# Performance work log

Hardware: AMD Instinct MI355X
Metric: run time of the kernel (lower is better)

## Reference

```python
import math
import jax, jax.numpy as jnp
from jax import lax

D_MODEL = 2048
BATCH = 2
SEQ = 4096
DEPTH = 2

GRID_W = 64
CTX_LEN = 256
N_MIXERS = 2
N_MLA_LAYERS = (DEPTH + N_MIXERS - 1) // N_MIXERS
N_HYENA_LAYERS = DEPTH // N_MIXERS
NORM_EPS = 1e-6
MLA_HEADS = 16
MLA_Q_RANK = 512
MLA_KV_RANK = 256
MLA_NOPE_DIM = 128
MLA_ROPE_DIM = 64
MLA_V_DIM = 128
MLA_IN_DIM = MLA_Q_RANK + MLA_KV_RANK + MLA_ROPE_DIM
ROPE_THETA = 10000.0
Q_BLOCK = 128
HYENA_ORDER = 2
HYENA_SHORT = 3
HYENA_BANDS = 16
HYENA_EMB = 1 + 2 * HYENA_BANDS
HYENA_FILTER_WIDTH = 64
HYENA_TARGET = 1e-2
HYENA_FAST_PCT = 0.3
HYENA_SLOW_PCT = 1.5
N_EXPERTS = 16
EC_CAPACITY_FACTOR = 2
EXPERT_FF = 1024


F32 = jnp.float32


def rmsnorm(x, g):
    x32 = x.astype(F32)
    y = x32 * lax.rsqrt(jnp.mean(x32 * x32, axis=-1, keepdims=True) + NORM_EPS)
    return (y * g.astype(F32)).astype(x.dtype)


def ada_modulation(cvec, w, b):
    m = jax.nn.silu(cvec) @ w + b
    return m.reshape(cvec.shape[0], 6, D_MODEL)


def modulate(h, shift, scale):
    return h * (1 + scale[:, None, :]) + shift[:, None, :]


def axial_rope_tables(rows):
    row = jnp.broadcast_to(jnp.arange(rows)[:, None], (rows, GRID_W)).reshape(-1).astype(F32)
    col = jnp.broadcast_to(jnp.arange(GRID_W)[None, :], (rows, GRID_W)).reshape(-1).astype(F32)
    n_freq = MLA_ROPE_DIM // 4
    inv = ROPE_THETA ** (-jnp.arange(n_freq, dtype=F32) / n_freq)
    ang = jnp.concatenate([row[:, None] * inv, col[:, None] * inv], axis=-1)
    return jnp.cos(ang), jnp.sin(ang)


def apply_rope(x, cos, sin):
    half = MLA_ROPE_DIM // 2
    x32 = x.astype(F32)
    x1, x2 = x32[..., :half], x32[..., half:]
    out = jnp.concatenate([x1 * cos - x2 * sin, x2 * cos + x1 * sin], axis=-1)
    return out.astype(x.dtype)


def mla_latents(h, w_in, g_q, g_kv, w_uq, w_ukv, with_queries):
    B, L, _ = h.shape
    if with_queries:
        proj = h @ w_in
        cq, rest = proj[..., :MLA_Q_RANK], proj[..., MLA_Q_RANK:]
    else:
        rest = h @ w_in[:, MLA_Q_RANK:]
    ckv, k_rope = rest[..., :MLA_KV_RANK], rest[..., MLA_KV_RANK:]
    kv = (rmsnorm(ckv, g_kv) @ w_ukv).reshape(B, L, MLA_HEADS, MLA_NOPE_DIM + MLA_V_DIM)
    k_nope, v = kv[..., :MLA_NOPE_DIM], kv[..., MLA_NOPE_DIM:]
    if with_queries:
        q = (rmsnorm(cq, g_q) @ w_uq).reshape(B, L, MLA_HEADS, MLA_NOPE_DIM + MLA_ROPE_DIM)
        return k_nope, k_rope, v, q[..., :MLA_NOPE_DIM], q[..., MLA_NOPE_DIM:]
    return k_nope, k_rope, v


def block_attention(q_nope, q_rope, k_nope, k_rope, v):
    B, L = q_nope.shape[:2]
    nb = L // Q_BLOCK
    scale = (MLA_NOPE_DIM + MLA_ROPE_DIM) ** -0.5

    def split(t):
        return jnp.moveaxis(t.reshape((B, nb, Q_BLOCK) + t.shape[2:]), 1, 0)

    def one_block(args):
        qn, qr = args
        s = jnp.einsum('bqhd,bkhd->bhqk', qn, k_nope) + jnp.einsum('bqhr,bkr->bhqk', qr, k_rope)
        p = jax.nn.softmax(s.astype(F32) * scale, axis=-1).astype(v.dtype)
        return jnp.einsum('bhqk,bkhd->bqhd', p, v)

    o = lax.map(one_block, (split(q_nope), split(q_rope)))
    return jnp.moveaxis(o, 0, 1).reshape(B, L, MLA_HEADS * MLA_V_DIM)


def mla_mixer(h, h_c, rows, ctx_out, w_in, g_q, g_kv, w_uq, w_ukv, w_o):
    cos, sin = axial_rope_tables(rows)
    kn, kr, v, qn, qr = mla_latents(h, w_in, g_q, g_kv, w_uq, w_ukv, True)
    qr = apply_rope(qr, cos[:, None, :], sin[:, None, :])
    kr = apply_rope(kr, cos, sin)
    ctx_side = mla_latents(h_c, w_in, g_q, g_kv, w_uq, w_ukv, ctx_out)
    kn_c, kr_c, v_c = ctx_side[0], ctx_side[1], ctx_side[2]
    o = block_attention(qn, qr,
                        jnp.concatenate([kn, kn_c], axis=1),
                        jnp.concatenate([kr, kr_c], axis=1),
                        jnp.concatenate([v, v_c], axis=1))
    y = o @ w_o
    y_c = None
    if ctx_out:
        y_c = block_attention(ctx_side[3], ctx_side[4], kn_c, kr_c, v_c) @ w_o
    return y, y_c


def hyena_filters(L, w1, b1, w2, b2, w3, b3, freq):
    t = jnp.arange(L, dtype=F32) / L
    w = 2 * math.pi * jnp.arange(L, dtype=F32) / L
    bands = jnp.linspace(1e-4, HYENA_BANDS - 1, HYENA_BANDS, dtype=F32)
    ang = w[:, None] * bands[None, :]
    z = jnp.concatenate([t[:, None], jnp.cos(ang), -jnp.sin(ang)], axis=-1)
    fr = freq.astype(F32)
    a = jnp.sin(fr * (z @ w1.astype(F32) + b1.astype(F32)))
    a = jnp.sin(fr * (a @ w2.astype(F32) + b2.astype(F32)))
    hf = (a @ w3.astype(F32) + b3.astype(F32)).reshape(L, HYENA_ORDER, 2, D_MODEL)
    max_decay = math.log(HYENA_TARGET) / HYENA_FAST_PCT
    min_decay = math.log(HYENA_TARGET) / HYENA_SLOW_PCT
    deltas = jnp.linspace(min_decay, max_decay, D_MODEL, dtype=F32)
    hf = hf * jnp.exp(-t[:, None] * jnp.abs(deltas))[:, None, None, :]
    fwd = hf[:, :, 0]
    bwd = hf[1:, :, 1][::-1]
    k2 = jnp.concatenate([fwd, jnp.zeros((1, HYENA_ORDER, D_MODEL), F32), bwd], axis=0)
    k2 = k2 * lax.rsqrt(jnp.sum(k2 * k2, axis=0, keepdims=True) + NORM_EPS)
    return jnp.fft.rfft(k2, axis=0)


def short_conv(u, w, b):
    L = u.shape[1]
    up = jnp.pad(u, ((0, 0), (1, 1), (0, 0)))
    return up[:, :L] * w[0] + up[:, 1:L + 1] * w[1] + up[:, 2:] * w[2] + b


def long_conv(z, kf, skip):
    L = z.shape[1]
    z32 = z.astype(F32)
    zf = jnp.fft.rfft(z32, n=2 * L, axis=1)
    y = jnp.fft.irfft(zf * kf[None], n=2 * L, axis=1)[:, :L]
    return (y + skip.astype(F32) * z32).astype(z.dtype)


def hyena_mixer(h, w_in, conv_w, conv_b, f_w1, f_b1, f_w2, f_b2, f_w3, f_b3, f_freq, skip, w_out):
    L = h.shape[1]
    u = short_conv(h @ w_in, conv_w, conv_b)
    v, x1, x2 = u[..., :D_MODEL], u[..., D_MODEL:2 * D_MODEL], u[..., 2 * D_MODEL:]
    kf = hyena_filters(L, f_w1, f_b1, f_w2, f_b2, f_w3, f_b3, f_freq)
    z = x1 * long_conv(v, kf[:, 0], skip[0])
    z = x2 * long_conv(z, kf[:, 1], skip[1])
    return z @ w_out


def expert_choice_ffn(h, w_router, w_gate, w_up, w_down):
    B, T, D = h.shape
    cap = EC_CAPACITY_FACTOR * T // N_EXPERTS
    aff = jax.nn.softmax((h @ w_router).astype(F32), axis=-1)
    g, idx = lax.top_k(jnp.swapaxes(aff, 1, 2), cap)
    xg = jax.vmap(lambda hb, ib: hb[ib])(h, idx)
    a = jnp.einsum('becd,edf->becf', xg, w_gate)
    u = jnp.einsum('becd,edf->becf', xg, w_up)
    y = jnp.einsum('becf,efd->becd', jax.nn.silu(a) * u, w_down) * g[..., None].astype(h.dtype)
    return jax.vmap(lambda ib, yb: jnp.zeros((T, D), h.dtype).at[ib.reshape(-1)].add(yb.reshape(-1, D)))(idx, y)


def setup_inputs(seed: int = 0) -> dict:
    key = jax.random.key(seed)
    ks = jax.random.split(key, 32)
    D, E, F = D_MODEL, N_EXPERTS, EXPERT_FF
    nm, nh = N_MLA_LAYERS, N_HYENA_LAYERS

    def nrm(k, shape, scale):
        return jax.random.normal(k, shape, F32) * scale

    return {
        'x': nrm(ks[0], (BATCH, SEQ, D), 1.0),
        'c': nrm(ks[1], (BATCH, D), 1.0),
        'ctx': nrm(ks[2], (BATCH, CTX_LEN, D), 1.0),
        'c_ctx': nrm(ks[3], (D,), 1.0),
        'ada_w': nrm(ks[4], (DEPTH, D, 6 * D), 0.5 * D ** -0.5),
        'ada_b': nrm(ks[5], (DEPTH, 6 * D), 0.01),
        'norm_g': 1.0 + nrm(ks[6], (DEPTH, 2, D), 0.01),
        'final_g': 1.0 + nrm(ks[7], (D,), 0.01),
        'mla_w_in': nrm(ks[8], (nm, D, MLA_IN_DIM), D ** -0.5),
        'mla_g_q': 1.0 + nrm(ks[9], (nm, MLA_Q_RANK), 0.01),
        'mla_g_kv': 1.0 + nrm(ks[10], (nm, MLA_KV_RANK), 0.01),
        'mla_w_uq': nrm(ks[11], (nm, MLA_Q_RANK, MLA_HEADS * (MLA_NOPE_DIM + MLA_ROPE_DIM)), MLA_Q_RANK ** -0.5),
        'mla_w_ukv': nrm(ks[12], (nm, MLA_KV_RANK, MLA_HEADS * (MLA_NOPE_DIM + MLA_V_DIM)), MLA_KV_RANK ** -0.5),
        'mla_w_o': nrm(ks[13], (nm, MLA_HEADS * MLA_V_DIM, D), (MLA_HEADS * MLA_V_DIM) ** -0.5),
        'hy_w_in': nrm(ks[14], (nh, D, 3 * D), D ** -0.5),
        'hy_conv_w': nrm(ks[15], (nh, HYENA_SHORT, 3 * D), 0.6),
        'hy_conv_b': nrm(ks[16], (nh, 3 * D), 0.01),
        'hy_f_w1': nrm(ks[17], (nh, HYENA_EMB, HYENA_FILTER_WIDTH), HYENA_EMB ** -0.5),
        'hy_f_b1': nrm(ks[18], (nh, HYENA_FILTER_WIDTH), 0.1),
        'hy_f_w2': nrm(ks[19], (nh, HYENA_FILTER_WIDTH, HYENA_FILTER_WIDTH), HYENA_FILTER_WIDTH ** -0.5),
        'hy_f_b2': nrm(ks[20], (nh, HYENA_FILTER_WIDTH), 0.1),
        'hy_f_w3': nrm(ks[21], (nh, HYENA_FILTER_WIDTH, HYENA_ORDER * 2 * D), HYENA_FILTER_WIDTH ** -0.5),
        'hy_f_b3': nrm(ks[22], (nh, HYENA_ORDER * 2 * D), 0.01),
        'hy_f_freq': 1.0 + nrm(ks[23], (nh, HYENA_FILTER_WIDTH), 0.1),
        'hy_skip': nrm(ks[24], (nh, HYENA_ORDER, D), 0.5),
        'hy_w_out': nrm(ks[25], (nh, D, D), D ** -0.5),
        'moe_w_router': nrm(ks[26], (DEPTH, D, E), D ** -0.5),
        'moe_w_gate': nrm(ks[27], (DEPTH, E, D, F), D ** -0.5),
        'moe_w_up': nrm(ks[28], (DEPTH, E, D, F), D ** -0.5),
        'moe_w_down': nrm(ks[29], (DEPTH, E, F, D), F ** -0.5),
    }


def reference(x, c, ctx, c_ctx, ada_w, ada_b, norm_g, final_g,
              mla_w_in, mla_g_q, mla_g_kv, mla_w_uq, mla_w_ukv, mla_w_o,
              hy_w_in, hy_conv_w, hy_conv_b, hy_f_w1, hy_f_b1, hy_f_w2, hy_f_b2,
              hy_f_w3, hy_f_b3, hy_f_freq, hy_skip, hy_w_out,
              moe_w_router, moe_w_gate, moe_w_up, moe_w_down):
    ROWS = x.shape[1] // GRID_W
    for i in range(DEPTH):
        kind = i % N_MIXERS
        m = i // N_MIXERS
        ctx_out = any(j % N_MIXERS == 0 for j in range(i + 1, DEPTH))
        ctx_in = ctx_out or kind == 0
        mod = ada_modulation(c, ada_w[i], ada_b[i])
        h = modulate(rmsnorm(x, norm_g[i, 0]), mod[:, 0], mod[:, 1])
        h_c, mod_c = None, None
        if ctx_in:
            mod_c = ada_modulation(c_ctx[None], ada_w[i], ada_b[i])
            h_c = modulate(rmsnorm(ctx, norm_g[i, 0]), mod_c[:, 0], mod_c[:, 1])
        if kind == 0:
            y, y_c = mla_mixer(h, h_c, ROWS, ctx_out, mla_w_in[m], mla_g_q[m], mla_g_kv[m],
                               mla_w_uq[m], mla_w_ukv[m], mla_w_o[m])
        else:
            hp = (hy_w_in[m], hy_conv_w[m], hy_conv_b[m], hy_f_w1[m], hy_f_b1[m], hy_f_w2[m],
                  hy_f_b2[m], hy_f_w3[m], hy_f_b3[m], hy_f_freq[m], hy_skip[m], hy_w_out[m])
            y = hyena_mixer(h, *hp)
            y_c = hyena_mixer(h_c, *hp) if ctx_out else None
        x = x + mod[:, 2][:, None, :] * y
# ... rest of the reference not shown
```

## Files before the change

### kernel.hip

```cpp
#include <hip/hip_runtime.h>
#include <cstdio>
#include <cstdint>
namespace pg8 {
#define PG8_LAS __attribute__((address_space(3)))
typedef unsigned short bf16_t;
typedef short bf16x8 __attribute__((ext_vector_type(8)));
typedef float f32x4 __attribute__((ext_vector_type(4)));
typedef unsigned u32x4 __attribute__((ext_vector_type(4)));
constexpr int BM = 256, BK = 64, HALF = 128, HTB = HALF * BK * 2  , STAGE_BYTES = 8 * HTB, NXCD = 8, WGM = 8;

__host__ __device__ __forceinline__ int lds_byte(int r, int c) { const int st = (r >> 4) * 2 + (c >> 5), rr = r & 15, cc = c & 31, ob = rr * 64 + cc * 2; return st * 1024 + (ob ^ (((ob >> 9) & 1) << 5)); }
__host__ __device__ __forceinline__ void stage_rc(int b, int& R, int& C) { const int st = b / 1024, sb = b % 1024, swz = sb ^ (((sb >> 9) & 1) << 5); R = (st >> 1) * 16 + swz / 64; C = (st & 1) * 32 + (swz % 64) / 2; }
__host__ __device__ __forceinline__ int perm32(int rho) { const int n = rho >> 4, i = rho & 15; return 8 * (i >> 2) + 4 * n + (i & 3); }

struct Unit { int pm, pn; };
struct Gemm { const bf16_t* A; const bf16_t* Bt; int M, N, K; };

struct StaticOrder {
    int nM, nN, nwg, G, c;
    __host__ __device__ void init(int M, int N, int G_, int c_) { nM = M / BM; nN = N / BM; nwg = nM * nN; G = G_; c = c_; }
    __host__ __device__ bool next(int i, Unit& u) const {
        const long L = (long)i * G + c; if (L >= nwg) return false;
        int wgid = (int)L; { const int q = nwg / NXCD, r = nwg % NXCD, xcd = wgid % NXCD, off = wgid / NXCD; wgid = (xcd < r ? xcd * (q + 1) : r * (q + 1) + (xcd - r) * q) + off; }
        const int nig = WGM * nN, gid = wgid / nig, fm = gid * WGM, gsz = (nM - fm) < WGM ? (nM - fm) : WGM;
// ... 491 lines not shown
        bf16* a2s = WSP(bf16, WS_A2S); bf16* a2rs = WSP(bf16, WS_A2RS);
        const int lp = F.tid >> 6, j = F.tid & 63;
        for (int un = F.vcu; un < SEQ / 8; un += F.G) {
            const int l = un * 8 + lp;
            const float t = (float)l / (float)SEQ, w = 6.283185307179586f * (float)l / (float)SEQ;
            float pre = b1[j] + t * w1[j];
#pragma unroll
            for (int i = 0; i < 16; ++i) { const float band = 1e-4f + (float)i * ((15.0f - 1e-4f) / 15.0f); const float ang = w * band;
                pre += cosf(ang) * w1[(1 + i) * 64 + j] - sinf(ang) * w1[(17 + i) * 64 + j]; }
            const float f = fr[j];
            __syncthreads();
            h1s[lp * 64 + j] = sinf(f * pre);
            __syncthreads();
            float p2 = b2[j];
#pragma unroll 8
            for (int i = 0; i < 64; ++i) p2 += h1s[lp * 64 + i] * w2[i * 64 + j];
            const float a = sinf(f * p2);
            const unsigned hi = pk2(a, 0.f) & 0xffffu; const unsigned lo = pk2(a - bf_lo(hi), 0.f) & 0xffffu;
            bf16* r0 = a2s + (size_t)l * 256; r0[j] = (bf16)hi; r0[64 + j] = (bf16)hi; r0[128 + j] = (bf16)lo; r0[192 + j] = 0;
            bf16* r1 = a2rs + (size_t)((SEQ - l) & (SEQ - 1)) * 256;
            if (l >= 1) { r1[j] = (bf16)hi; r1[64 + j] = (bf16)hi; r1[128 + j] = (bf16)lo; r1[192 + j] = 0; } else { r1[j] = 0; r1[64 + j] = 0; r1[128 + j] = 0; r1[192 + j] = 0; }
        }
        const float* w3 = arg_in(21); bf16* w3s = WSP(bf16, WS_W3S);
        for (int r = F.vcu * 512 + F.tid; r < 8192; r += F.G * 512) {
            const int dir = r >> 12, o = (r >> 11) & 1, d = r & 2047; const float* src = w3 + o * 4096 + dir * 2048 + d; bf16* dst = w3s + (size_t)r * 256;
#pragma unroll 4
            for (int j8 = 0; j8 < 8; ++j8) { unsigned h[8], lw[8];
#pragma unroll
                for (int q = 0; q < 8; ++q) { const float v = src[(size_t)(j8 * 8 + q) * 8192]; h[q] = pk2(v, 0.f) & 0xffffu; lw[q] = pk2(v - bf_lo(h[q]), 0.f) & 0xffffu; }
                const v4u H = {h[0] | (h[1] << 16), h[2] | (h[3] << 16), h[4] | (h[5] << 16), h[6] | (h[7] << 16)}, Lw = {lw[0] | (lw[1] << 16), lw[2] | (lw[3] << 16), lw[4] | (lw[5] << 16), lw[6] | (lw[7] << 16)};
                *(v4u*)(dst + j8 * 8) = H; *(v4u*)(dst + 64 + j8 * 8) = Lw; *(v4u*)(dst + 128 + j8 * 8) = H; *(v4u*)(dst + 192 + j8 * 8) = (v4u){0u, 0u, 0u, 0u}; }
        }
    }
#endif
#ifndef NO_PD
    {
        f32x2* cs = WSP(f32x2, WS_CS);
        for (int i = F.vcu * 512 + F.tid; i < SEQ * 32; i += F.G * 512) { const int l = i >> 5, q = i & 31; const float pos = (float)((q < 16) ? (l >> 6) : (l & 63));
            const float inv = powf(10000.0f, -(float)(q & 15) / 16.0f); const float ang = pos * inv; cs[i] = (f32x2){cosf(ang), sinf(ang)}; }
        f32x2* tw = WSP(f32x2, WS_TW);
        for (int i = F.vcu * 512 + F.tid; i < 8192; i += F.G * 512) { float s, c; if (i < 4096) sincospif((float)i / 2048.0f, &s, &c); else sincospif((float)(i - 4096) / 4096.0f, &s, &c); tw[i] = (f32x2){c, -s}; }
    }
#endif
}

__device__ __forceinline__ void norm_store(const f32x4 (&v)[8], float rstd, const float* g, const float* shift, const float* scale, bf16* orow, int lane) {
#pragma unroll
    for (int j = 0; j < 8; ++j) { const int c = 4 * (64 * j + lane); const f32x4 g4 = *(const f32x4*)(g + c), sh = *(const f32x4*)(shift + c), sc = *(const f32x4*)(scale + c);
        const f32x4 y = v[j] * rstd * g4 * (1.0f + sc) + sh; v2u o; o.x = pk2(y[0], y[1]); o.y = pk2(y[2], y[3]); *(v2u*)(orow + c) = o; }
}
__device__ __forceinline__ void p1_norm0(Frame& F) {
    const int lane = opq(F.tid) & 63;
    const int gw = F.vcu * NWAVES + F.wave, NGW = F.G * NWAVES;
    const float* mod = WSP(float, WS_MOD); bf16* H = WSP(bf16, WS_H); const float* xin = arg_in(0); const float* cin = arg_in(2); const float* ng = arg_in(6);
// ... 99 lines not shown
#pragma unroll
        for (int i = 0; i < 8; ++i) { cgt += (key[i] > prefix) ? 1 : 0; ceq += (key[i] == prefix) ? 1 : 0; }
        int pk = (ceq << 16) | cgt, inc = pk;
#pragma unroll
        for (int o = 1; o < 64; o <<= 1) { const int y = __shfl_up(inc, o); if (lane >= o) inc += y; }
        __syncthreads();
        if (lane == 63) red[16 + F.wave] = inc;
        __syncthreads();
        int wpre = 0, total = 0;
#pragma unroll
        for (int w = 0; w < 8; ++w) { const int x = red[16 + w]; if (w < F.wave) wpre += x; total += x; }
        const int exc = wpre + inc - pk;
        const int need = CAP - (total & 0xffff);
        int eqb = exc >> 16, gtb = exc & 0xffff;
        int slotv[8];
#pragma unroll
        for (int i = 0; i < 8; ++i) { const bool gt = key[i] > prefix, eq = key[i] == prefix; const bool s = gt || (eq && eqb < need);
            const int before = gtb + (eqb < need ? eqb : need);
            slotv[i] = s ? before : -1; gtb += gt ? 1 : 0; eqb += eq ? 1 : 0; }
#pragma unroll
        for (int i = 0; i < 8; ++i) if (slotv[i] >= 0) sel[slotv[i]] = 8 * F.tid + i;
        if (part == 0) { int* tr = tok + (size_t)be * SEQ + 8 * F.tid; *(int4*)tr = make_int4(slotv[0], slotv[1], slotv[2], slotv[3]); *(int4*)(tr + 4) = make_int4(slotv[4], slotv[5], slotv[6], slotv[7]); }
        __syncthreads();
#pragma unroll
        for (int i = 0; i < 8; ++i) { const int sl = part * 64 + F.wave * 8 + i; const int t = sel[sl];
            const v4u* src = (const v4u*)(H + ((size_t)b * SEQ + t) * DM) + lane; v4u* dst = (v4u*)(XG + ((size_t)e * 1024 + b * CAP + sl) * DM) + lane;
            const v4u r0 = src[0], r1 = src[64], r2 = src[128], r3 = src[192]; dst[0] = r0; dst[64] = r1; dst[128] = r2; dst[192] = r3; }
        __syncthreads();
    }
}
template <bool FINAL>
__device__ __forceinline__ void p12_combine_norm(Frame& F, int layer) {
    const int lane = opq(F.tid) & 63;
    const int gw = F.vcu * NWAVES + F.wave, NGW = F.G * NWAVES;
    float* X = WSP(float, WS_X1); bf16* H = WSP(bf16, WS_H); const float* aff = WSP(float, WS_AFF); const int* tok = WSP(int, WS_TOK); const bf16* Y = WSP(bf16, WS_Y);
    const float* modl = WSP(float, WS_MOD) + (size_t)layer * 3 * 6 * DM; const float* gfin = FINAL ? arg_in(7) : arg_in(6) + (size_t)((layer + 1) * 2) * DM;
    for (int row = gw; row < MX; row += NGW) {
        const int b = row >> 12, t = row & 4095; float* xr = X + (size_t)row * DM; const float* g5 = modl + (size_t)b * 6 * DM + 5 * DM;
        f32x4 v[8], acc[8];
#pragma unroll
        for (int j = 0; j < 8; ++j) { v[j] = *(const f32x4*)(xr + 4 * (64 * j + lane)); acc[j] = (f32x4){0.f, 0.f, 0.f, 0.f}; }
        int sv = -1; float av = 0.f;
        if (lane < 16) { sv = tok[((size_t)b * NE + lane) * SEQ + t]; av = aff[((size_t)b * NE + lane) * SEQ + t]; }
#pragma unroll
        for (int e = 0; e < 16; ++e) { const int s = __builtin_amdgcn_readlane(sv, e); const float a = __builtin_bit_cast(float, __builtin_amdgcn_readlane(__builtin_bit_cast(int, av), e));
            if (s >= 0) { const bf16* yr = Y + ((size_t)e * 1024 + b * CAP + s) * DM;
#pragma unroll
                for (int j = 0; j < 8; ++j) { const v2u w = *(const v2u*)(yr + 4 * (64 * j + lane)); acc[j] += a * (f32x4){bf_lo(w.x), bf_hi(w.x), bf_lo(w.y), bf_hi(w.y)}; } } }
        float s2 = 0.f;
#pragma unroll
// ... 183 lines not shown
__device__ __forceinline__ void p6_attention(Frame& F) {
    const bf16* Q = WSP(bf16, WS_Q); const bf16* KV = WSP(bf16, WS_KV); const bf16* KR = WSP(bf16, WS_KROPE); bf16* O = WSP(bf16, WS_O);
    const int cslot = (int)((blockIdx.x >> 3) % 3u);
    if (cslot == 0) convert_late(F);
    const int nun = NB * NH * (SEQ / 256);
    for (int i = 0; ; ++i) {
        int bh, qb;
        if (F.G == 256) { if (i >= 2) break; const int x = blockIdx.x & 7, j = blockIdx.x >> 3; bh = (i * 8 + x) * 2 + (j >> 4); qb = j & 15; }
        else { const int L = i * F.G + (int)blockIdx.x; if (L >= nun) break; bh = L >> 4; qb = L & 15; }
        const int b = bh >> 4, h = bh & 15;
        if (i == 1 && cslot == 1) convert_late(F);
        __syncthreads();
        att::attn_body(Q + ((size_t)b * LT + qb * 256) * QW + h * 192, KV + (size_t)b * LT * KVW + h * 256, KR + (size_t)b * LT * 64, KV + (size_t)b * LT * KVW + h * 256 + 128,
                       O + ((size_t)b * SEQ + qb * 256) * DM + h * 128, LT, (char*)F.ldsg);
    }
    __syncthreads();
    if (cslot == 2) convert_late(F);
}

namespace hy {
typedef float cpx __attribute__((ext_vector_type(2)));
__device__ __forceinline__ cpx cmul(cpx a, cpx b) { return (cpx){a.x * b.x - a.y * b.y, a.x * b.y + a.y * b.x}; }
__device__ __forceinline__ cpx cmulc(cpx a, cpx b) { return (cpx){a.x * b.x + a.y * b.y, a.y * b.x - a.x * b.y}; }
__device__ __forceinline__ cpx cadd(cpx a, cpx b) { return a + b; }
__device__ __forceinline__ cpx csub(cpx a, cpx b) { return a - b; }
template <int S> __device__ __forceinline__ cpx mul_i(cpx a) { return S < 0 ? (cpx){a.y, -a.x} : (cpx){-a.y, a.x}; }
template <int S> __device__ __forceinline__ void dft4(cpx& x0, cpx& x1, cpx& x2, cpx& x3) {
    const cpx t0 = cadd(x0, x2), t1 = csub(x0, x2), t2 = cadd(x1, x3), t3 = mul_i<S>(csub(x1, x3));
    x0 = cadd(t0, t2); x2 = csub(t0, t2); x1 = cadd(t1, t3); x3 = csub(t1, t3);
}
template <int S> __device__ __forceinline__ cpx tw16(cpx a, int m) {
    constexpr float C1 = 0.9238795325112867f, S1 = 0.3826834323650898f, R = 0.7071067811865476f;
    cpx w;
    switch (m) { case 0: return a; case 1: w = (cpx){C1, -S1}; break; case 2: w = (cpx){R, -R}; break; case 3: w = (cpx){S1, -C1}; break; case 4: w = (cpx){0.f, -1.f}; break; case 6: w = (cpx){-R, -R}; break; default: w = (cpx){-C1, S1}; break; }
    if (S > 0) w.y = -w.y;
    return cmul(a, w);
}
template <int S> __device__ __forceinline__ void dft16(cpx (&v)[16]) {
#pragma unroll
    for (int a = 0; a < 4; ++a) { dft4<S>(v[a], v[a + 4], v[a + 8], v[a + 12]);
#pragma unroll
        for (int d = 1; d < 4; ++d) v[a + 4 * d] = tw16<S>(v[a + 4 * d], a * d); }
#pragma unroll
    for (int d = 0; d < 4; ++d) dft4<S>(v[4 * d], v[4 * d + 1], v[4 * d + 2], v[4 * d + 3]);
}
__device__ __forceinline__ constexpr int SL(int k) { return 4 * (k & 3) + (k >> 2); }
__device__ __forceinline__ int PI(int i) { return i + (i >> 4); }
typedef LAS cpx* lbuf;
typedef const LAS cpx* ltab;
__device__ __forceinline__ cpx tw_lookup(ltab T, int m) { return cmul(T[64 + (m >> 6)], T[m & 63]); }
__device__ __forceinline__ void tw_powers(cpx b, cpx (&p)[16]) {
    p[0] = (cpx){1.f, 0.f}; p[1] = b; p[2] = cmul(b, b); p[3] = cmul(p[2], b); p[4] = cmul(p[2], p[2]); p[5] = cmul(p[4], b); p[6] = cmul(p[4], p[2]); p[7] = cmul(p[4], p[3]); p[8] = cmul(p[4], p[4]);
    p[9] = cmul(p[8], b); p[10] = cmul(p[8], p[2]); p[11] = cmul(p[8], p[3]); p[12] = cmul(p[8], p[4]); p[13] = cmul(p[8], p[5]); p[14] = cmul(p[8], p[6]); p[15] = cmul(p[8], p[7]);
}
struct Addr { int a1, a2, a3; };
__device__ __forceinline__ void fwd12(lbuf buf, Addr A, const cpx (&pw1)[16], cpx b2) {
    cpx v[16], pw2[16];
    { lbuf b = buf + A.a1;
#pragma unroll
      for (int n = 0; n < 16; ++n) v[n] = b[n * 272];
      dft16<-1>(v);
#pragma unroll
      for (int k = 0; k < 16; ++k) b[k * 272] = k ? cmul(v[SL(k)], pw1[k]) : v[SL(k)]; }
    __syncthreads();
    { lbuf b = buf + A.a2;
#pragma unroll
      for (int n = 0; n < 16; ++n) v[n] = b[n * 17];
      tw_powers(b2, pw2);
      dft16<-1>(v);
#pragma unroll
      for (int k = 0; k < 16; ++k) b[k * 17] = k ? cmul(v[SL(k)], pw2[k]) : v[SL(k)]; }
    __syncthreads();
}
__device__ __forceinline__ void inv21(lbuf buf, Addr A, const cpx (&pw1)[16], cpx b2) {
    cpx v[16], pw2[16];
    { lbuf b = buf + A.a2; tw_powers(b2, pw2);
#pragma unroll
      for (int k = 0; k < 16; ++k) { const cpx x = b[k * 17]; v[k] = k ? cmulc(x, pw2[k]) : x; }
      dft16<1>(v);
#pragma unroll
      for (int n = 0; n < 16; ++n) b[n * 17] = v[SL(n)]; }
    __syncthreads();
    { lbuf b = buf + A.a1;
#pragma unroll
      for (int k = 0; k < 16; ++k) { const cpx x = b[k * 272]; v[k] = k ? cmulc(x, pw1[k]) : x; }
      dft16<1>(v);
#pragma unroll
      for (int n = 0; n < 16; ++n) b[n * 272] = v[SL(n)]; }
    __syncthreads();
}
template <int ORDER> __device__ __forceinline__ void conv_core(lbuf bx, lbuf bw, Addr A, int ap, bool special, float scale, const cpx (&pw1)[16], cpx b2) {
    fwd12(bx, A, pw1, b2);
    cpx v[16], u[16];
    { lbuf b = bx + A.a3;
#pragma unroll
      for (int n = 0; n < 16; ++n) v[n] = b[n]; }
    dft16<-1>(v);
    const float hs = 0.5f * scale;
    { lbuf bo = bw + A.a3; lbuf bp = bw + ap;
#pragma unroll
      for (int k3 = 0; k3 < 16; ++k3) {
        const cpx wf = bo[k3]; const cpx wp = (k3 == 0) ? bw[special ? ap - 1 : ap + 15] : bp[15 - k3];
        const cpx K = ORDER == 0 ? (cpx){(wf.x + wp.x) * hs, (wf.y - wp.y) * hs} : (cpx){(wf.y + wp.y) * hs, -(wf.x - wp.x) * hs};
        u[k3] = cmul(v[SL(k3)], K); } }
    dft16<1>(u);
    { lbuf b = bx + A.a3;
#pragma unroll
      for (int n = 0; n < 16; ++n) b[n] = u[SL(n)]; }
    __syncthreads();
    inv21(bx, A, pw1, b2);
}
}

__device__ __forceinline__ void p14_hyena_conv(Frame& F) {
    const int lane = opq(F.tid) & 63;
    using namespace hy;
    lbuf bufX = (lbuf)F.lds; lbuf bufW = (lbuf)(F.lds + 69632);
    LAS float* red = (LAS float*)(F.lds + 139264);
    LAS cpx* tab = (LAS cpx*)(F.lds + 139264 + 64);
    const float* HF = WSP(float, WS_HF);
    const bf16* U = WSP(bf16, WS_U); bf16* ZT = WSP(bf16, WS_ZT);
    const float* b3 = arg_in(22); const float* cw = arg_in(15); const float* cb = arg_in(16); const float* skip = arg_in(24);
    __syncthreads();
    if (F.tid < 256) { const f32x2* twg = WSP(f32x2, WS_TW); const int q = F.tid >> 6, i = F.tid & 63; tab[F.tid] = twg[(q >> 1) * 4096 + ((q & 1) ? 64 * i : i)]; }
    __syncthreads();
    const int t0_ = F.tid, e = t0_ >> 8, j = t0_ & 255;
    cpx pw1[16];
    tw_powers(tw_lookup(tab, j), pw1); const cpx b2 = tw_lookup(tab, 16 * (j & 15));
    Addr A; A.a1 = j + (j >> 4); A.a2 = (j >> 4) * 272 + (j & 15); A.a3 = j * 17;
    const int k1 = j >> 4, k2 = j & 15; const bool special = (e == 0 && j == 0);
    const int ap = e ? (15 - k1) * 272 + (15 - k2) * 17 : (k1 ? (16 - k1) * 272 + (15 - k2) * 17 : (k2 ? (16 - k2) * 17 : 1));
    lbuf bx = bufX + e * 4352; lbuf bw = bufW + e * 4352;
#define HY_ISSUE(T, raw) do { const int ch = (T) * DM + d; \
        _Pragma("unroll") for (int b = 0; b < 2; ++b) { const bf16* pr = U + (size_t)ch * MX + b * SEQ + n0; raw.m[b] = *(const v4u*)pr; raw.l[b] = t > 0 ? pr[-1] : (bf16)0; raw.r[b] = t < 511 ? pr[8] : (bf16)0; } } while (0)
#define HY_CONV(T, raw, dst) do { const int ch = (T) * DM + d; const float w0 = cw[ch], w1 = cw[3 * DM + ch], w2 = cw[6 * DM + ch], bs = cb[ch]; \
        _Pragma("unroll") for (int b = 0; b < 2; ++b) { const v4u m = raw.m[b]; \
            const float p[10] = {bf1(raw.l[b]), bf_lo(m.x), bf_hi(m.x), bf_lo(m.y), bf_hi(m.y), bf_lo(m.z), bf_hi(m.z), bf_lo(m.w), bf_hi(m.w), bf1(raw.r[b])}; \
            _Pragma("unroll") for (int i = 0; i < 8; ++i) { const float uu = w0 * p[i] + w1 * p[i + 1] + w2 * p[i + 2] + bs; if (b == 0) dst[i].x = uu; else dst[i].y = uu; } } } while (0)
    struct Raw { v4u m[2]; bf16 l[2], r[2]; };
#define HY_TW8() cpx tw8[8]; { const cpx th = tab[192 + (t >> 3)]; _Pragma("unroll") for (int i = 0; i < 8; ++i) tw8[i] = cmul(th, tab[128 + 8 * (t & 7) + i]); }
#pragma unroll 1
    for (int d = F.vcu; d < DM; d += F.G) {
        int t = F.tid; asm volatile("" : "+v"(t));
        const int n0 = 8 * t, p0 = n0 + (t >> 1);
        Raw rv, r1; HY_ISSUE(0, rv); HY_ISSUE(1, r1);
        __syncthreads();
        {
            const float* h00 = HF + (size_t)d * SEQ + n0; const float* h10 = h00 + (size_t)2048 * SEQ; const float* h01 = h00 + (size_t)4096 * SEQ; const float* h11 = h01 + (size_t)2048 * SEQ;
            const f32x4 a00 = *(const f32x4*)h00, b00 = *(const f32x4*)(h00 + 4), a10 = *(const f32x4*)h10, b10 = *(const f32x4*)(h10 + 4);
            const f32x4 a01 = *(const f32x4*)h01, b01 = *(const f32x4*)(h01 + 4), a11 = *(const f32x4*)h11, b11 = *(const f32x4*)(h11 + 4);
            const float bb00 = b3[d], bb01 = b3[2048 + d], bb10 = b3[4096 + d], bb11 = b3[6144 + d];
            const float adel = 3.0701134573253944f + (float)d * ((15.350567286626972f - 3.0701134573253944f) / 2047.0f);
            float ss0 = 0.f, ss1 = 0.f; HY_TW8();
#pragma unroll
            for (int i = 0; i < 8; ++i) { const int n = n0 + i; const float df = __expf(-((float)n * (1.0f / 4096.0f)) * adel), db = __expf(-((float)(4096 - n) * (1.0f / 4096.0f)) * adel);
                const float f00 = (i < 4 ? a00[i & 3] : b00[i & 3]) + bb00, f10 = (i < 4 ? a10[i & 3] : b10[i & 3]) + bb10, f01 = (i < 4 ? a01[i & 3] : b01[i & 3]) + bb01, f11 = (i < 4 ? a11[i & 3] : b11[i & 3]) + bb11;
                const float a0 = f00 * df, a1 = f10 * df;
                const float c0 = n ? f01 * db : 0.f, c1 = n ? f11 * db : 0.f;
                ss0 += a0 * a0 + c0 * c0; ss1 += a1 * a1 + c1 * c1;
                bufW[p0 + i] = (cpx){a0 + c0, a1 + c1};
                bufW[4352 + p0 + i] = cmul((cpx){a0 - c0, a1 - c1}, tw8[i]); }
            ss0 = wave_sum(ss0); ss1 = wave_sum(ss1);
            if (lane == 0) { red[F.wave * 2] = ss0; red[F.wave * 2 + 1] = ss1; }
        }
        __syncthreads();
        float rs0 = 0.f, rs1 = 0.f;
#pragma unroll
        for (int w = 0; w < 8; ++w) { rs0 += red[w * 2]; rs1 += red[w * 2 + 1]; }
        rs0 = (1.0f / sqrtf(rs0 + EPS)) * (1.0f / 8192.0f); rs1 = (1.0f / sqrtf(rs1 + EPS)) * (1.0f / 8192.0f);
        { fwd12(bw, A, pw1, b2); cpx v[16]; lbuf b = bw + A.a3;
#pragma unroll
          for (int n = 0; n < 16; ++n) v[n] = b[n];
          dft16<-1>(v);
#pragma unroll
          for (int k = 0; k < 16; ++k) b[k] = v[SL(k)]; }
        cpx vv[8];
        HY_CONV(0, rv, vv);
        const float sk0 = skip[d], sk1 = skip[DM + d];
        { HY_TW8();
#pragma unroll
        for (int i = 0; i < 8; ++i) { bufX[p0 + i] = vv[i]; bufX[4352 + p0 + i] = cmul(vv[i], tw8[i]); } }
        __syncthreads();
        conv_core<0>(bx, bw, A, ap, special, rs0, pw1, b2);
        Raw r2; HY_ISSUE(2, r2);
        { cpx x1c[8]; HY_CONV(1, r1, x1c); HY_TW8();
#pragma unroll
        for (int i = 0; i < 8; ++i) { const cpx ye = bufX[p0 + i], yo = bufX[4352 + p0 + i]; const cpx y = cadd(ye, cmulc(yo, tw8[i]));
            vv[i] = (cpx){x1c[i].x * (y.x + sk0 * vv[i].x), x1c[i].y * (y.y + sk0 * vv[i].y)};
            bufX[p0 + i] = vv[i]; bufX[4352 + p0 + i] = cmul(vv[i], tw8[i]); } }
        __syncthreads();
        conv_core<1>(bx, bw, A, ap, special, rs1, pw1, b2);
        cpx x2c[8]; HY_CONV(2, r2, x2c); HY_TW8();
        unsigned ob0[4], ob1[4];
#pragma unroll
        for (int i = 0; i < 8; i += 2) { float z0[2], z1[2];
#pragma unroll
            for (int q = 0; q < 2; ++q) { const cpx ye = bufX[p0 + i + q], yo = bufX[4352 + p0 + i + q]; const cpx y = cadd(ye, cmulc(yo, tw8[i + q]));
                z0[q] = x2c[i + q].x * (y.x + sk1 * vv[i + q].x); z1[q] = x2c[i + q].y * (y.y + sk1 * vv[i + q].y); }
            ob0[i >> 1] = pk2(z0[0], z0[1]); ob1[i >> 1] = pk2(z1[0], z1[1]); }
        *(v4u*)(ZT + (size_t)d * MX + n0) = (v4u){ob0[0], ob0[1], ob0[2], ob0[3]};
        *(v4u*)(ZT + (size_t)d * MX + SEQ + n0) = (v4u){ob1[0], ob1[1], ob1[2], ob1[3]};
    }
    __syncthreads();
#undef HY_ISSUE
#undef HY_CONV
#undef HY_TW8
}


#ifndef MK_SINGLE
#define MK_SINGLE 1
#endif
struct Args { const float* in[30]; float* out; unsigned char* ws; int ph_lo, ph_hi; };
__global__ void __launch_bounds__(NWAVES * 64, 2) mk_fwd(Args args) {
    extern __shared__ __attribute__((aligned(16))) unsigned char lds[];
    Frame F;
    F.lds = (LAS unsigned char*)lds; F.ldsg = lds;
    F.tid = threadIdx.x; F.wave = __builtin_amdgcn_readfirstlane(F.tid >> 6);
    F.G = gridDim.x; { const int bx = blockIdx.x; F.vcu = (F.G % 8 == 0) ? (bx % 8) * (F.G / 8) + bx / 8 : bx; }
    F.out = args.out; F.ws = args.ws;
    volatile LAS unsigned* MISC = (volatile LAS unsigned*)(F.lds + MISC_OFF);
    if (F.tid < 32) MISC[F.tid] = 0u;
    __syncthreads();
    unsigned* ctl = (unsigned*)(F.ws + WS_CTL);
    XcdBarrier bar; bar.bar = ctl + CW_BAR; bar.x = 0; bar.st = nullptr;
    if (MK_SINGLE) bar = xcd_barrier_post(ctl + CW_BAR, MISC + 8);
    const int lo = args.ph_lo, hi = args.ph_hi;
#ifndef PH_MASK
#define PH_MASK 0x1fffff
#endif
#ifndef PROBE_DUP
// ... 8 lines not shown
    using namespace pg8;
    const bf16_t* Hb = WSP(bf16_t, WS_H);
    float* mod = WSP(float, WS_MOD);

    if (IN(0)) REP(0) { p0_prologue(F); } SEAM(0);
    if (IN(1)) REP(1) { p1_norm0(F); } SEAM(1);
    if (IN(2)) REP(2) {
        Gemm g{Hb, WSP(bf16_t, WS_WIN), MT, INPAD, DM}; StaticOrder S; S.init(MT, INPAD, F.G, (int)blockIdx.x);
        EpiF32Plain E{WSP(float, WS_PROJ), INPAD, 0x7fffffff};
        gemm_phase<EpiF32Plain, StaticOrder, true, true>(F.lds, g, S, E);
        {
            __syncthreads();
            Gemm g2{WSP(bf16_t, WS_W3S), WSP(bf16_t, WS_A2S), 8192, 4096, 256}; HfOrder S2{F.G, (int)blockIdx.x, 136};
            EpiF32Plain E2{WSP(float, WS_HF), 4096, 15};
            gemm_phase<EpiF32Plain, HfOrder, true, true>(F.lds, g2, S2, E2);
        }
    } SEAM(2);
    if (IN(3)) REP(3) { p3_latent(F); } SEAM(3);
    if (IN(4)) REP(4) {
        { Gemm g{WSP(bf16_t, WS_CQN), WSP(bf16_t, WS_WUQ), MT, QW, QRANK}; StaticOrder S; S.init(MT, QW, F.G, (int)blockIdx.x);
          EpiQRope E{WSP(bf16_t, WS_Q), WSP(float, WS_CS)};
          gemm_phase<EpiQRope, StaticOrder, true, true>(F.lds, g, S, E); }
        __syncthreads();
        { Gemm g{WSP(bf16_t, WS_CKVN), WSP(bf16_t, WS_WUKV), MT, KVW, KVRANK}; StaticOrder S; S.init(MT, KVW, F.G, (int)blockIdx.x);
          EpiBf16Plain E{WSP(bf16_t, WS_KV), KVW, 0x7fffffff};
          gemm_phase<EpiBf16Plain, StaticOrder, true, true>(F.lds, g, S, E); }
    } SEAM(4);
    if (IN(5)) REP(5) { p6_attention(F); } SEAM(5);
    if (IN(6)) REP(6) {
        Gemm g{WSP(bf16_t, WS_O), WSP(bf16_t, WS_WO), MX, DM, DM}; StaticOrder S; S.init(MX, DM, F.G, (int)blockIdx.x);
        EpiResid E{arg_in(0), WSP(float, WS_X1), mod + 2 * DM, 6 * DM};
        gemm_phase<EpiResid, StaticOrder, true, true>(F.lds, g, S, E);
    } SEAM(6);
#define MOE_PHASES(layer, pb) \
    if (IN(pb)) REP(pb) { p8_norm_router(F, layer); } SEAM(pb); \
    if (IN((pb) + 1)) REP((pb) + 1) { p9_select_gather(F); } SEAM((pb) + 1); \
    if (IN((pb) + 2)) REP((pb) + 2) {     \
        Gemm g{WSP(bf16_t, WS_XG), WSP(bf16_t, WS_WGU) + (size_t)(layer) * NE * 2048 * DM, MROWS, 2048, DM}; MoeOrder S{F.G, (int)blockIdx.x}; \
        EpiSwiGLU E{WSP(bf16_t, WS_ACT)}; \
        gemm_phase<EpiSwiGLU, MoeOrder, true, true>(F.lds, g, S, E); \
    } SEAM((pb) + 2); \
    if (IN((pb) + 3)) REP((pb) + 3) {     \
        Gemm g{WSP(bf16_t, WS_ACT), WSP(bf16_t, WS_WD) + (size_t)(layer) * NE * 2048 * FFD, MROWS, 2048, FFD}; MoeOrder S{F.G, (int)blockIdx.x}; \
        EpiBf16Plain E{WSP(bf16_t, WS_Y), DM, 7}; \
        gemm_phase<EpiBf16Plain, MoeOrder, true, true>(F.lds, g, S, E); \
    } SEAM((pb) + 3);
    MOE_PHASES(0, 7)
// ... 46 lines not shown
```

Before: 2.030 ms.

## Restructure Hyena FFT loop, parallelize W3 repack, batch gather loads, reverse KV tile order

Several unrelated tweaks land together. The W3 bf16 hi/lo repack is flattened so each thread handles one (row, j8) chunk, spreading it across more threads. The MoE gather issues all eight row loads before any stores to raise memory-level parallelism. The Hyena mixer's three FFT passes are folded into one rolled loop with a new dft16p and inline-asm complex multiplies in the FFT, likely to cut code size and register pressure, though the rolled loop adds branching. The KV up-projection GEMM walks tiles in reverse block order, presumably to balance load or reuse cache after the preceding Q GEMM.

Result: faster. 1.986 ms (-2.1%).

```diff
diff --git a/kernel.hip b/kernel.hip
--- a/kernel.hip
+++ b/kernel.hip
@@ -537,14 +537,14 @@
             if (l >= 1) { r1[j] = (bf16)hi; r1[64 + j] = (bf16)hi; r1[128 + j] = (bf16)lo; r1[192 + j] = 0; } else { r1[j] = 0; r1[64 + j] = 0; r1[128 + j] = 0; r1[192 + j] = 0; }
         }
         const float* w3 = arg_in(21); bf16* w3s = WSP(bf16, WS_W3S);
-        for (int r = F.vcu * 512 + F.tid; r < 8192; r += F.G * 512) {
+        for (int it = F.vcu * 512 + F.tid; it < 8192 * 8; it += F.G * 512) {
+            const int j8 = it >> 13, r = it & 8191;
             const int dir = r >> 12, o = (r >> 11) & 1, d = r & 2047; const float* src = w3 + o * 4096 + dir * 2048 + d; bf16* dst = w3s + (size_t)r * 256;
-#pragma unroll 4
-            for (int j8 = 0; j8 < 8; ++j8) { unsigned h[8], lw[8];
-#pragma unroll
-                for (int q = 0; q < 8; ++q) { const float v = src[(size_t)(j8 * 8 + q) * 8192]; h[q] = pk2(v, 0.f) & 0xffffu; lw[q] = pk2(v - bf_lo(h[q]), 0.f) & 0xffffu; }
-                const v4u H = {h[0] | (h[1] << 16), h[2] | (h[3] << 16), h[4] | (h[5] << 16), h[6] | (h[7] << 16)}, Lw = {lw[0] | (lw[1] << 16), lw[2] | (lw[3] << 16), lw[4] | (lw[5] << 16), lw[6] | (lw[7] << 16)};
-                *(v4u*)(dst + j8 * 8) = H; *(v4u*)(dst + 64 + j8 * 8) = Lw; *(v4u*)(dst + 128 + j8 * 8) = H; *(v4u*)(dst + 192 + j8 * 8) = (v4u){0u, 0u, 0u, 0u}; }
+            unsigned h[8], lw[8];
+#pragma unroll
+            for (int q = 0; q < 8; ++q) { const float v = src[(size_t)(j8 * 8 + q) * 8192]; h[q] = pk2(v, 0.f) & 0xffffu; lw[q] = pk2(v - bf_lo(h[q]), 0.f) & 0xffffu; }
+            const v4u H = {h[0] | (h[1] << 16), h[2] | (h[3] << 16), h[4] | (h[5] << 16), h[6] | (h[7] << 16)}, Lw = {lw[0] | (lw[1] << 16), lw[2] | (lw[3] << 16), lw[4] | (lw[5] << 16), lw[6] | (lw[7] << 16)};
+            *(v4u*)(dst + j8 * 8) = H; *(v4u*)(dst + 64 + j8 * 8) = Lw; *(v4u*)(dst + 128 + j8 * 8) = H; *(v4u*)(dst + 192 + j8 * 8) = (v4u){0u, 0u, 0u, 0u};
         }
     }
 #endif
@@ -690,10 +690,16 @@
         for (int i = 0; i < 8; ++i) if (slotv[i] >= 0) sel[slotv[i]] = 8 * F.tid + i;
         if (part == 0) { int* tr = tok + (size_t)be * SEQ + 8 * F.tid; *(int4*)tr = make_int4(slotv[0], slotv[1], slotv[2], slotv[3]); *(int4*)(tr + 4) = make_int4(slotv[4], slotv[5], slotv[6], slotv[7]); }
         __syncthreads();
+        { v4u rr[8][4];
 #pragma unroll
         for (int i = 0; i < 8; ++i) { const int sl = part * 64 + F.wave * 8 + i; const int t = sel[sl];
-            const v4u* src = (const v4u*)(H + ((size_t)b * SEQ + t) * DM) + lane; v4u* dst = (v4u*)(XG + ((size_t)e * 1024 + b * CAP + sl) * DM) + lane;
-            const v4u r0 = src[0], r1 = src[64], r2 = src[128], r3 = src[192]; dst[0] = r0; dst[64] = r1; dst[128] = r2; dst[192] = r3; }
+            const v4u* src = (const v4u*)(H + ((size_t)b * SEQ + t) * DM) + lane;
+#pragma unroll
+            for (int q = 0; q < 4; ++q) rr[i][q] = src[64 * q]; }
+#pragma unroll
+        for (int i = 0; i < 8; ++i) { const int sl = part * 64 + F.wave * 8 + i; v4u* dst = (v4u*)(XG + ((size_t)e * 1024 + b * CAP + sl) * DM) + lane;
+#pragma unroll
+            for (int q = 0; q < 4; ++q) dst[64 * q] = rr[i][q]; } }
         __syncthreads();
     }
 }
@@ -923,6 +929,11 @@
 typedef float cpx __attribute__((ext_vector_type(2)));
 __device__ __forceinline__ cpx cmul(cpx a, cpx b) { return (cpx){a.x * b.x - a.y * b.y, a.x * b.y + a.y * b.x}; }
 __device__ __forceinline__ cpx cmulc(cpx a, cpx b) { return (cpx){a.x * b.x + a.y * b.y, a.y * b.x - a.x * b.y}; }
+__device__ __forceinline__ float f_mul(float a, float b) { float r; asm("v_mul_f32 %0, %1, %2" : "=v"(r) : "v"(a), "v"(b)); return r; }
+__device__ __forceinline__ float f_fma(float a, float b, float c) { float r; asm("v_fma_f32 %0, %1, %2, %3" : "=v"(r) : "v"(a), "v"(b), "v"(c)); return r; }
+__device__ __forceinline__ float f_fms(float a, float b, float c) { float r; asm("v_fma_f32 %0, %1, %2, -%3" : "=v"(r) : "v"(a), "v"(b), "v"(c)); return r; }
+__device__ __forceinline__ cpx cmul_s(cpx a, cpx b) { const float t = f_mul(a.y, b.y), u = f_mul(a.y, b.x); return (cpx){f_fms(a.x, b.x, t), f_fma(a.x, b.y, u)}; }
+__device__ __forceinline__ cpx cmulc_s(cpx a, cpx b) { const float t = f_mul(a.y, b.y), u = f_mul(a.x, b.y); return (cpx){f_fma(a.x, b.x, t), f_fms(a.y, b.x, u)}; }
 __device__ __forceinline__ cpx cadd(cpx a, cpx b) { return a + b; }
 __device__ __forceinline__ cpx csub(cpx a, cpx b) { return a - b; }
 template <int S> __device__ __forceinline__ cpx mul_i(cpx a) { return S < 0 ? (cpx){a.y, -a.x} : (cpx){-a.y, a.x}; }
@@ -946,6 +957,14 @@
     for (int d = 0; d < 4; ++d) dft4<S>(v[4 * d], v[4 * d + 1], v[4 * d + 2], v[4 * d + 3]);
 }
 __device__ __forceinline__ constexpr int SL(int k) { return 4 * (k & 3) + (k >> 2); }
+template <int S> __device__ __forceinline__ void dft16p(cpx (&v)[16]) {
+#pragma unroll
+    for (int a = 0; a < 4; ++a) { dft4<S>(v[4 * a], v[4 * a + 1], v[4 * a + 2], v[4 * a + 3]);
+#pragma unroll
+        for (int d = 1; d < 4; ++d) v[4 * a + d] = tw16<S>(v[4 * a + d], a * d); }
+#pragma unroll
+    for (int d = 0; d < 4; ++d) dft4<S>(v[d], v[4 + d], v[8 + d], v[12 + d]);
+}
 __device__ __forceinline__ int PI(int i) { return i + (i >> 4); }
 typedef LAS cpx* lbuf;
 typedef const LAS cpx* ltab;
@@ -962,7 +981,7 @@
       for (int n = 0; n < 16; ++n) v[n] = b[n * 272];
       dft16<-1>(v);
 #pragma unroll
-      for (int k = 0; k < 16; ++k) b[k * 272] = k ? cmul(v[SL(k)], pw1[k]) : v[SL(k)]; }
+      for (int k = 0; k < 16; ++k) b[k * 272] = k ? cmul_s(v[SL(k)], pw1[k]) : v[SL(k)]; }
     __syncthreads();
     { lbuf b = buf + A.a2;
 #pragma unroll
@@ -984,32 +1003,11 @@
     __syncthreads();
     { lbuf b = buf + A.a1;
 #pragma unroll
-      for (int k = 0; k < 16; ++k) { const cpx x = b[k * 272]; v[k] = k ? cmulc(x, pw1[k]) : x; }
+      for (int k = 0; k < 16; ++k) { const cpx x = b[k * 272]; v[k] = k ? cmulc_s(x, pw1[k]) : x; }
       dft16<1>(v);
 #pragma unroll
       for (int n = 0; n < 16; ++n) b[n * 272] = v[SL(n)]; }
     __syncthreads();
-}
-template <int ORDER> __device__ __forceinline__ void conv_core(lbuf bx, lbuf bw, Addr A, int ap, bool special, float scale, const cpx (&pw1)[16], cpx b2) {
-    fwd12(bx, A, pw1, b2);
-    cpx v[16], u[16];
-    { lbuf b = bx + A.a3;
-#pragma unroll
-      for (int n = 0; n < 16; ++n) v[n] = b[n]; }
-    dft16<-1>(v);
-    const float hs = 0.5f * scale;
-    { lbuf bo = bw + A.a3; lbuf bp = bw + ap;
-#pragma unroll
-      for (int k3 = 0; k3 < 16; ++k3) {
-        const cpx wf = bo[k3]; const cpx wp = (k3 == 0) ? bw[special ? ap - 1 : ap + 15] : bp[15 - k3];
-        const cpx K = ORDER == 0 ? (cpx){(wf.x + wp.x) * hs, (wf.y - wp.y) * hs} : (cpx){(wf.y + wp.y) * hs, -(wf.x - wp.x) * hs};
-        u[k3] = cmul(v[SL(k3)], K); } }
-    dft16<1>(u);
-    { lbuf b = bx + A.a3;
-#pragma unroll
-      for (int n = 0; n < 16; ++n) b[n] = u[SL(n)]; }
-    __syncthreads();
-    inv21(bx, A, pw1, b2);
 }
 }
 
@@ -1042,72 +1040,92 @@
 #define HY_TW8() cpx tw8[8]; { const cpx th = tab[192 + (t >> 3)]; _Pragma("unroll") for (int i = 0; i < 8; ++i) tw8[i] = cmul(th, tab[128 + 8 * (t & 7) + i]); }
 #pragma unroll 1
     for (int d = F.vcu; d < DM; d += F.G) {
-        int t = F.tid; asm volatile("" : "+v"(t));
-        const int n0 = 8 * t, p0 = n0 + (t >> 1);
-        Raw rv, r1; HY_ISSUE(0, rv); HY_ISSUE(1, r1);
-        __syncthreads();
-        {
-            const float* h00 = HF + (size_t)d * SEQ + n0; const float* h10 = h00 + (size_t)2048 * SEQ; const float* h01 = h00 + (size_t)4096 * SEQ; const float* h11 = h01 + (size_t)2048 * SEQ;
-            const f32x4 a00 = *(const f32x4*)h00, b00 = *(const f32x4*)(h00 + 4), a10 = *(const f32x4*)h10, b10 = *(const f32x4*)(h10 + 4);
-            const f32x4 a01 = *(const f32x4*)h01, b01 = *(const f32x4*)(h01 + 4), a11 = *(const f32x4*)h11, b11 = *(const f32x4*)(h11 + 4);
-            const float bb00 = b3[d], bb01 = b3[2048 + d], bb10 = b3[4096 + d], bb11 = b3[6144 + d];
-            const float adel = 3.0701134573253944f + (float)d * ((15.350567286626972f - 3.0701134573253944f) / 2047.0f);
-            float ss0 = 0.f, ss1 = 0.f; HY_TW8();
-#pragma unroll
-            for (int i = 0; i < 8; ++i) { const int n = n0 + i; const float df = __expf(-((float)n * (1.0f / 4096.0f)) * adel), db = __expf(-((float)(4096 - n) * (1.0f / 4096.0f)) * adel);
-                const float f00 = (i < 4 ? a00[i & 3] : b00[i & 3]) + bb00, f10 = (i < 4 ? a10[i & 3] : b10[i & 3]) + bb10, f01 = (i < 4 ? a01[i & 3] : b01[i & 3]) + bb01, f11 = (i < 4 ? a11[i & 3] : b11[i & 3]) + bb11;
-                const float a0 = f00 * df, a1 = f10 * df;
-                const float c0 = n ? f01 * db : 0.f, c1 = n ? f11 * db : 0.f;
-                ss0 += a0 * a0 + c0 * c0; ss1 += a1 * a1 + c1 * c1;
-                bufW[p0 + i] = (cpx){a0 + c0, a1 + c1};
-                bufW[4352 + p0 + i] = cmul((cpx){a0 - c0, a1 - c1}, tw8[i]); }
-            ss0 = wave_sum(ss0); ss1 = wave_sum(ss1);
-            if (lane == 0) { red[F.wave * 2] = ss0; red[F.wave * 2 + 1] = ss1; }
+        const float sk0 = skip[d], sk1 = skip[DM + d];
+        float rs0 = 0.f, rs1 = 0.f; cpx vv[8];
+#pragma unroll 1
+        for (int c = 0; c < 3; ++c) {
+            int t = F.tid; asm volatile("" : "+v"(t));
+            const int n0 = 8 * t, p0 = n0 + (t >> 1);
+            lbuf bb = c ? bx : bw;
+            if (c == 0) {
+                __syncthreads();
+                const float* h00 = HF + (size_t)d * SEQ + n0; const float* h10 = h00 + (size_t)2048 * SEQ; const float* h01 = h00 + (size_t)4096 * SEQ; const float* h11 = h01 + (size_t)2048 * SEQ;
+                const f32x4 a00 = *(const f32x4*)h00, b00 = *(const f32x4*)(h00 + 4), a10 = *(const f32x4*)h10, b10 = *(const f32x4*)(h10 + 4);
+                const f32x4 a01 = *(const f32x4*)h01, b01 = *(const f32x4*)(h01 + 4), a11 = *(const f32x4*)h11, b11 = *(const f32x4*)(h11 + 4);
+                const float bb00 = b3[d], bb01 = b3[2048 + d], bb10 = b3[4096 + d], bb11 = b3[6144 + d];
+                const float adel = 3.0701134573253944f + (float)d * ((15.350567286626972f - 3.0701134573253944f) / 2047.0f);
+                float ss0 = 0.f, ss1 = 0.f; HY_TW8();
+#pragma unroll
+                for (int i = 0; i < 8; ++i) { const int n = n0 + i; const float df = __expf(-((float)n * (1.0f / 4096.0f)) * adel), db = __expf(-((float)(4096 - n) * (1.0f / 4096.0f)) * adel);
+                    const float f00 = (i < 4 ? a00[i & 3] : b00[i & 3]) + bb00, f10 = (i < 4 ? a10[i & 3] : b10[i & 3]) + bb10, f01 = (i < 4 ? a01[i & 3] : b01[i & 3]) + bb01, f11 = (i < 4 ? a11[i & 3] : b11[i & 3]) + bb11;
+                    const float a0 = f00 * df, a1 = f10 * df;
+                    const float c0 = n ? f01 * db : 0.f, c1 = n ? f11 * db : 0.f;
+                    ss0 += a0 * a0 + c0 * c0; ss1 += a1 * a1 + c1 * c1;
+                    bufW[p0 + i] = (cpx){a0 + c0, a1 + c1};
+                    bufW[4352 + p0 + i] = cmul((cpx){a0 - c0, a1 - c1}, tw8[i]); }
+                ss0 = wave_sum(ss0); ss1 = wave_sum(ss1);
+                if (lane == 0) { red[F.wave * 2] = ss0; red[F.wave * 2 + 1] = ss1; }
+            } else if (c == 1) {
+                Raw rv; HY_ISSUE(0, rv); HY_CONV(0, rv, vv); HY_TW8();
+#pragma unroll
+                for (int i = 0; i < 8; ++i) { bufX[p0 + i] = vv[i]; bufX[4352 + p0 + i] = cmul(vv[i], tw8[i]); }
+            }
+            __syncthreads();
+            if (c == 0) {
+#pragma unroll
+                for (int w = 0; w < 8; ++w) { rs0 += red[w * 2]; rs1 += red[w * 2 + 1]; }
+                rs0 = (1.0f / sqrtf(rs0 + EPS)) * (1.0f / 8192.0f); rs1 = (1.0f / sqrtf(rs1 + EPS)) * (1.0f / 8192.0f);
+            }
+            fwd12(bb, A, pw1, b2);
+            cpx v[16];
+            { lbuf q = bb + A.a3;
+#pragma unroll
+              for (int n = 0; n < 16; ++n) v[n] = q[n]; }
+            dft16<-1>(v);
+            if (c == 0) {
+                lbuf q = bb + A.a3;
+#pragma unroll
+                for (int k = 0; k < 16; ++k) q[k] = v[SL(k)];
+            } else {
+                const float hs = 0.5f * (c == 1 ? rs0 : rs1); const bool o1 = c == 2;
+                { lbuf bo = bw + A.a3; lbuf bp = bw + ap;
+#pragma unroll
+                  for (int k3 = 0; k3 < 16; ++k3) {
+                    const cpx wf = bo[k3]; const cpx wp = (k3 == 0) ? bw[special ? ap - 1 : ap + 15] : bp[15 - k3];
+                    const cpx K = o1 ? (cpx){(wf.y + wp.y) * hs, -(wf.x - wp.x) * hs} : (cpx){(wf.x + wp.x) * hs, (wf.y - wp.y) * hs};
+                    v[SL(k3)] = cmul(v[SL(k3)], K); } }
+                dft16p<1>(v);
+                { lbuf q = bb + A.a3;
+#pragma unroll
+                  for (int n = 0; n < 16; ++n) q[n] = v[n]; }
+                __syncthreads();
+                inv21(bb, A, pw1, b2);
+                if (c == 1) {
+                    Raw r1; HY_ISSUE(1, r1); cpx x1c[8]; HY_CONV(1, r1, x1c); HY_TW8();
+#pragma unroll
+                    for (int i = 0; i < 8; ++i) { const cpx ye = bufX[p0 + i], yo = bufX[4352 + p0 + i]; const cpx y = cadd(ye, cmulc(yo, tw8[i]));
+                        vv[i] = (cpx){x1c[i].x * (y.x + sk0 * vv[i].x), x1c[i].y * (y.y + sk0 * vv[i].y)};
+                        bufX[p0 + i] = vv[i]; bufX[4352 + p0 + i] = cmul(vv[i], tw8[i]); }
+                } else {
+                    Raw r2; HY_ISSUE(2, r2); cpx x2c[8]; HY_CONV(2, r2, x2c); HY_TW8();
+                    unsigned ob0[4], ob1[4];
+#pragma unroll
+                    for (int i = 0; i < 8; i += 2) { float z0[2], z1[2];
+#pragma unroll
+                        for (int q = 0; q < 2; ++q) { const cpx ye = bufX[p0 + i + q], yo = bufX[4352 + p0 + i + q]; const cpx y = cadd(ye, cmulc(yo, tw8[i + q]));
+                            z0[q] = x2c[i + q].x * (y.x + sk1 * vv[i + q].x); z1[q] = x2c[i + q].y * (y.y + sk1 * vv[i + q].y); }
+                        ob0[i >> 1] = pk2(z0[0], z0[1]); ob1[i >> 1] = pk2(z1[0], z1[1]); }
+                    *(v4u*)(ZT + (size_t)d * MX + n0) = (v4u){ob0[0], ob0[1], ob0[2], ob0[3]};
+                    *(v4u*)(ZT + (size_t)d * MX + SEQ + n0) = (v4u){ob1[0], ob1[1], ob1[2], ob1[3]};
+                }
+            }
         }
-        __syncthreads();
-        float rs0 = 0.f, rs1 = 0.f;
-#pragma unroll
-        for (int w = 0; w < 8; ++w) { rs0 += red[w * 2]; rs1 += red[w * 2 + 1]; }
-        rs0 = (1.0f / sqrtf(rs0 + EPS)) * (1.0f / 8192.0f); rs1 = (1.0f / sqrtf(rs1 + EPS)) * (1.0f / 8192.0f);
-        { fwd12(bw, A, pw1, b2); cpx v[16]; lbuf b = bw + A.a3;
-#pragma unroll
-          for (int n = 0; n < 16; ++n) v[n] = b[n];
-          dft16<-1>(v);
-#pragma unroll
-          for (int k = 0; k < 16; ++k) b[k] = v[SL(k)]; }
-        cpx vv[8];
-        HY_CONV(0, rv, vv);
-        const float sk0 = skip[d], sk1 = skip[DM + d];
-        { HY_TW8();
-#pragma unroll
-        for (int i = 0; i < 8; ++i) { bufX[p0 + i] = vv[i]; bufX[4352 + p0 + i] = cmul(vv[i], tw8[i]); } }
-        __syncthreads();
-        conv_core<0>(bx, bw, A, ap, special, rs0, pw1, b2);
-        Raw r2; HY_ISSUE(2, r2);
-        { cpx x1c[8]; HY_CONV(1, r1, x1c); HY_TW8();
-#pragma unroll
-        for (int i = 0; i < 8; ++i) { const cpx ye = bufX[p0 + i], yo = bufX[4352 + p0 + i]; const cpx y = cadd(ye, cmulc(yo, tw8[i]));
-            vv[i] = (cpx){x1c[i].x * (y.x + sk0 * vv[i].x), x1c[i].y * (y.y + sk0 * vv[i].y)};
-            bufX[p0 + i] = vv[i]; bufX[4352 + p0 + i] = cmul(vv[i], tw8[i]); } }
-        __syncthreads();
-        conv_core<1>(bx, bw, A, ap, special, rs1, pw1, b2);
-        cpx x2c[8]; HY_CONV(2, r2, x2c); HY_TW8();
-        unsigned ob0[4], ob1[4];
-#pragma unroll
-        for (int i = 0; i < 8; i += 2) { float z0[2], z1[2];
-#pragma unroll
-            for (int q = 0; q < 2; ++q) { const cpx ye = bufX[p0 + i + q], yo = bufX[4352 + p0 + i + q]; const cpx y = cadd(ye, cmulc(yo, tw8[i + q]));
-                z0[q] = x2c[i + q].x * (y.x + sk1 * vv[i + q].x); z1[q] = x2c[i + q].y * (y.y + sk1 * vv[i + q].y); }
-            ob0[i >> 1] = pk2(z0[0], z0[1]); ob1[i >> 1] = pk2(z1[0], z1[1]); }
-        *(v4u*)(ZT + (size_t)d * MX + n0) = (v4u){ob0[0], ob0[1], ob0[2], ob0[3]};
-        *(v4u*)(ZT + (size_t)d * MX + SEQ + n0) = (v4u){ob1[0], ob1[1], ob1[2], ob1[3]};
     }
     __syncthreads();
 #undef HY_ISSUE
 #undef HY_CONV
 #undef HY_TW8
 }
-
 
 #ifndef MK_SINGLE
 #define MK_SINGLE 1
@@ -1162,7 +1180,7 @@
           EpiQRope E{WSP(bf16_t, WS_Q), WSP(float, WS_CS)};
           gemm_phase<EpiQRope, StaticOrder, true, true>(F.lds, g, S, E); }
         __syncthreads();
-        { Gemm g{WSP(bf16_t, WS_CKVN), WSP(bf16_t, WS_WUKV), MT, KVW, KVRANK}; StaticOrder S; S.init(MT, KVW, F.G, (int)blockIdx.x);
+        { Gemm g{WSP(bf16_t, WS_CKVN), WSP(bf16_t, WS_WUKV), MT, KVW, KVRANK}; StaticOrder S; S.init(MT, KVW, F.G, (int)(F.G - 1 - blockIdx.x));
           EpiBf16Plain E{WSP(bf16_t, WS_KV), KVW, 0x7fffffff};
           gemm_phase<EpiBf16Plain, StaticOrder, true, true>(F.lds, g, S, E); }
     } SEAM(4);
```
